# Kernel optimization log

Hardware: AMD Instinct MI355X
Metric: run time of the kernel (lower is better)

## Reference

```python
import math
import jax
import jax.numpy as jnp
from jax import lax

D_MODEL = 1024
BATCH = 32
SEQ = 2048
DEPTH = 1
DEC_BATCH = 8
DEC_SEQ = 16
PAST_LEN = 4096

CHUNK = 64
Q_BLOCK = 128
DIFF_HEADS = 8
DIFF_HEAD_DIM = 64
DIFF_V_DIM = 2 * DIFF_HEAD_DIM
MLA_HEADS = 16
MLA_NOPE_DIM = 64
MLA_ROPE_DIM = 32
MLA_V_DIM = 64
MLA_Q_LORA = 256
MLA_KV_LORA = 256
D_FF = 4 * D_MODEL
NUM_BUCKETS = 32
MAX_DISTANCE = 128
ROPE_THETA = 10000.0
EPS = 1e-6
NEG_INF = -1e30

DIFF_QK_W = DIFF_HEADS * 2 * DIFF_HEAD_DIM
DIFF_V_W = DIFF_HEADS * DIFF_V_DIM
IN_COLS = 2 * DIFF_QK_W + DIFF_V_W + MLA_Q_LORA + MLA_KV_LORA + MLA_ROPE_DIM + 2 * D_MODEL


def _in_splits():
    sizes = (DIFF_QK_W, DIFF_QK_W, DIFF_V_W, MLA_Q_LORA, MLA_KV_LORA, MLA_ROPE_DIM, D_MODEL, D_MODEL)
    out, acc = [], 0
    for s in sizes[:-1]:
        acc += s
        out.append(acc)
    return tuple(out)


def _rmsnorm(x, g):
    xf = x.astype(jnp.float32)
    y = xf * lax.rsqrt(jnp.mean(xf * xf, axis=-1, keepdims=True) + EPS) * g.astype(jnp.float32)
    return y.astype(x.dtype)


def _rope(x, pos):
    r = x.shape[-1]
    half = r // 2
    inv = jnp.power(ROPE_THETA, -jnp.arange(half, dtype=jnp.float32) * 2.0 / r)
    ang = pos.astype(jnp.float32)[:, None] * inv[None, :]
    ang = ang.reshape((ang.shape[0],) + (1,) * (x.ndim - 3) + (half,))
    cos, sin = jnp.cos(ang), jnp.sin(ang)
    xf = x.astype(jnp.float32)
    x1, x2 = xf[..., :half], xf[..., half:]
    return jnp.concatenate([x1 * cos - x2 * sin, x2 * cos + x1 * sin], axis=-1).astype(x.dtype)


def _t5_bias(q_pos, k_pos, table):
    rel = k_pos[None, :] - q_pos[:, None]
    half = NUM_BUCKETS // 2
    max_exact = half // 2
    n = jnp.abs(rel)
    nf = jnp.maximum(n, max_exact).astype(jnp.float32)
    large = max_exact + (jnp.log(nf / max_exact) / math.log(MAX_DISTANCE / max_exact)
                         * (half - max_exact)).astype(jnp.int32)
    large = jnp.minimum(large, half - 1)
    bucket = jnp.where(rel > 0, half, 0) + jnp.where(n < max_exact, n, large)
    return jnp.transpose(table[bucket].astype(jnp.float32), (2, 0, 1))


def _chunk_mask(q_pos, k_pos):
    return (k_pos // CHUNK)[None, :] <= (q_pos // CHUNK)[:, None]


def _sweep_queries(fn, qs, q_pos):
    t = q_pos.shape[0]
    if t <= Q_BLOCK:
        return fn(*qs, q_pos)
    nb = t // Q_BLOCK

    def to_blocks(a):
        return jnp.moveaxis(a.reshape((a.shape[0], nb, Q_BLOCK) + a.shape[2:]), 1, 0)

    out = lax.map(lambda args: fn(*args[0], args[1]),
                  (tuple(to_blocks(a) for a in qs), q_pos.reshape(nb, Q_BLOCK)))
    out = jnp.moveaxis(out, 0, 1)
    return out.reshape((out.shape[0], t) + out.shape[3:])


def _diff_attention(q, k_all, v_all, q_pos, k_pos, rel_bias, lam, subln, lambda_init):
    b, kl = k_all.shape[0], k_all.shape[1]
    k = k_all.reshape(b, kl, DIFF_HEADS, 2, DIFF_HEAD_DIM)
    scale = DIFF_HEAD_DIM ** -0.5

    def block(qb, qp):
        s = jnp.einsum('bqhnd,bkhnd->bnhqk', qb, k).astype(jnp.float32) * scale
        s = s + _t5_bias(qp, k_pos, rel_bias)[None, None]
        s = jnp.where(_chunk_mask(qp, k_pos)[None, None, None], s, NEG_INF)
        p = jax.nn.softmax(s, axis=-1)
        a = (p[:, 0] - lam * p[:, 1]).astype(v_all.dtype)
        return jnp.einsum('bhqk,bkhe->bqhe', a, v_all)

    o = _sweep_queries(block, (q,), q_pos)
    return _rmsnorm(o, subln) * (1.0 - lambda_init)


def _mla_attention(q_lat, q_rope, ckv_all, kr_all, q_pos, k_pos):
    scale = (MLA_NOPE_DIM + MLA_ROPE_DIM) ** -0.5

    def block(ql, qr, qp):
        s = (jnp.einsum('bqhc,bkc->bhqk', ql, ckv_all)
             + jnp.einsum('bqhr,bkr->bhqk', qr, kr_all)).astype(jnp.float32) * scale
        s = jnp.where(_chunk_mask(qp, k_pos)[None, None], s, NEG_INF)
        p = jax.nn.softmax(s, axis=-1).astype(ckv_all.dtype)
        return jnp.einsum('bhqk,bkc->bqhc', p, ckv_all)

    return _sweep_queries(block, (q_lat, q_rope), q_pos)


def _layer(x, q_pos, k_pos, past, layer_idx, rel_bias, norm_mix, w_in, lam_q1, lam_k1, lam_q2, lam_k2,
           diff_subln, mla_q_norm, mla_w_uq, mla_kv_norm, mla_w_uk, mla_w_uv, w_o_diff, w_o_mla, w_out,
           norm_mlp, w_up, w_down):
    b, t, _ = x.shape
    h = _rmsnorm(x, norm_mix)
    z = jnp.einsum('btd,dc->btc', h, w_in)
    q_d, k_d, v_d, c_q, c_kv, k_r, g_d, g_m = jnp.split(z, _in_splits(), axis=-1)

    k_new = k_d.reshape(b, t, DIFF_HEADS, 2 * DIFF_HEAD_DIM)
    v_new = v_d.reshape(b, t, DIFF_HEADS, DIFF_V_DIM)
    ckv_new = _rmsnorm(c_kv, mla_kv_norm)
    kr_new = _rope(k_r, q_pos)
    if past is None:
        k_all, v_all, ckv_all, kr_all = k_new, v_new, ckv_new, kr_new
    else:
        k_all = jnp.concatenate([past[0], k_new], axis=1)
        v_all = jnp.concatenate([past[1], v_new], axis=1)
        ckv_all = jnp.concatenate([past[2], ckv_new], axis=1)
        kr_all = jnp.concatenate([past[3], kr_new], axis=1)

    lambda_init = 0.8 - 0.6 * math.exp(-0.3 * layer_idx)
    lam = (jnp.exp(jnp.sum(lam_q1.astype(jnp.float32) * lam_k1.astype(jnp.float32)))
           - jnp.exp(jnp.sum(lam_q2.astype(jnp.float32) * lam_k2.astype(jnp.float32))) + lambda_init)
    q = q_d.reshape(b, t, DIFF_HEADS, 2, DIFF_HEAD_DIM)
    diff_out = _diff_attention(q, k_all, v_all, q_pos, k_pos, rel_bias, lam, diff_subln, lambda_init)

    cq = _rmsnorm(c_q, mla_q_norm)
    qm = jnp.einsum('btc,chd->bthd', cq, mla_w_uq)
    q_nope, q_rope = qm[..., :MLA_NOPE_DIM], _rope(qm[..., MLA_NOPE_DIM:], q_pos)
    q_lat = jnp.einsum('bthd,chd->bthc', q_nope, mla_w_uk)
    o_lat = _mla_attention(q_lat, q_rope, ckv_all, kr_all, q_pos, k_pos)
    mla_out = jnp.einsum('bthc,chd->bthd', o_lat, mla_w_uv)

    o_d = jnp.einsum('bthe,hed->btd', diff_out, w_o_diff)
    o_m = jnp.einsum('bthe,hed->btd', mla_out, w_o_mla)
    merged = jax.nn.sigmoid(g_d) * o_d + jax.nn.sigmoid(g_m) * o_m
    x = x + jnp.einsum('btd,de->bte', merged, w_out)

    u = jax.nn.relu(jnp.einsum('btd,df->btf', _rmsnorm(x, norm_mlp), w_up))
    x = x + jnp.einsum('btf,fd->btd', u * u, w_down)
    return x, (k_new, v_new, ckv_new, kr_new)


def setup_inputs(seed: int = 0) -> dict:
    key = jax.random.key(seed)
    ks = jax.random.split(key, 32)

    def nrm(k, shape, scale):
        return jax.random.normal(k, shape, dtype=jnp.float32) * scale

    def gain(k, shape):
        return 1.0 + nrm(k, shape, 0.05)

    L = DEPTH
    return {
        'x_prompt': nrm(ks[0], (BATCH, SEQ, D_MODEL), 1.0),
        'x_sample': nrm(ks[1], (DEC_BATCH, DEC_SEQ, D_MODEL), 1.0),
        'cache_diff_k': nrm(ks[2], (L, DEC_BATCH, PAST_LEN, DIFF_HEADS, 2 * DIFF_HEAD_DIM), 1.0),
        'cache_diff_v': nrm(ks[3], (L, DEC_BATCH, PAST_LEN, DIFF_HEADS, DIFF_V_DIM), 1.0),
        'cache_mla_ckv': nrm(ks[4], (L, DEC_BATCH, PAST_LEN, MLA_KV_LORA), 1.0),
        'cache_mla_krope': nrm(ks[5], (L, DEC_BATCH, PAST_LEN, MLA_ROPE_DIM), 1.0),
        'rel_bias': nrm(ks[6], (NUM_BUCKETS, DIFF_HEADS), 0.5),
        'norm_mix': gain(ks[7], (L, D_MODEL)),
        'w_in': nrm(ks[8], (L, D_MODEL, IN_COLS), D_MODEL ** -0.5),
        'lam_q1': nrm(ks[9], (L, DIFF_HEAD_DIM), 0.1),
        'lam_k1': nrm(ks[10], (L, DIFF_HEAD_DIM), 0.1),
        'lam_q2': nrm(ks[11], (L, DIFF_HEAD_DIM), 0.1),
        'lam_k2': nrm(ks[12], (L, DIFF_HEAD_DIM), 0.1),
        'diff_subln': gain(ks[13], (L, DIFF_V_DIM)),
        'mla_q_norm': gain(ks[14], (L, MLA_Q_LORA)),
        'mla_w_uq': nrm(ks[15], (L, MLA_Q_LORA, MLA_HEADS, MLA_NOPE_DIM + MLA_ROPE_DIM), MLA_Q_LORA ** -0.5),
        'mla_kv_norm': gain(ks[16], (L, MLA_KV_LORA)),
        'mla_w_uk': nrm(ks[17], (L, MLA_KV_LORA, MLA_HEADS, MLA_NOPE_DIM), MLA_KV_LORA ** -0.5),
        'mla_w_uv': nrm(ks[18], (L, MLA_KV_LORA, MLA_HEADS, MLA_V_DIM), MLA_KV_LORA ** -0.5),
        'w_o_diff': nrm(ks[19], (L, DIFF_HEADS, DIFF_V_DIM, D_MODEL), DIFF_V_W ** -0.5),
        'w_o_mla': nrm(ks[20], (L, MLA_HEADS, MLA_V_DIM, D_MODEL), (MLA_HEADS * MLA_V_DIM) ** -0.5),
        'w_out': nrm(ks[21], (L, D_MODEL, D_MODEL), D_MODEL ** -0.5),
        'norm_mlp': gain(ks[22], (L, D_MODEL)),
        'w_up': nrm(ks[23], (L, D_MODEL, D_FF), D_MODEL ** -0.5),
        'w_down': nrm(ks[24], (L, D_FF, D_MODEL), D_FF ** -0.5),
        'norm_final': gain(ks[25], (D_MODEL,)),
    }


def reference(x_prompt, x_sample, cache_diff_k, cache_diff_v, cache_mla_ckv, cache_mla_krope, rel_bias,
              norm_mix, w_in, lam_q1, lam_k1, lam_q2, lam_k2, diff_subln, mla_q_norm, mla_w_uq, mla_kv_norm,
              mla_w_uk, mla_w_uv, w_o_diff, w_o_mla, w_out, norm_mlp, w_up, w_down, norm_final):
    past_len = cache_diff_k.shape[2]
    pos_p = jnp.arange(x_prompt.shape[1], dtype=jnp.int32)
    pos_s = past_len + jnp.arange(x_sample.shape[1], dtype=jnp.int32)
    kpos_s = jnp.arange(past_len + x_sample.shape[1], dtype=jnp.int32)

    xp, xs = x_prompt, x_sample
    rows_p, rows_s = [], []
    for l in range(DEPTH):
        lw = (norm_mix[l], w_in[l], lam_q1[l], lam_k1[l], lam_q2[l], lam_k2[l], diff_subln[l], mla_q_norm[l],
              mla_w_uq[l], mla_kv_norm[l], mla_w_uk[l], mla_w_uv[l], w_o_diff[l], w_o_mla[l], w_out[l],
              norm_mlp[l], w_up[l], w_down[l])
        xp, rp = _layer(xp, pos_p, pos_p, None, l, rel_bias, *lw)
        past = (cache_diff_k[l], cache_diff_v[l], cache_mla_ckv[l], cache_mla_krope[l])
        xs, rs = _layer(xs, pos_s, kpos_s, past, l, rel_bias, *lw)
        rows_p.append(rp)
        rows_s.append(rs)

    y_prompt = _rmsnorm(xp, norm_final)
    y_sample = _rmsnorm(xs, norm_final)
    new_diff_k_prompt = jnp.stack([r[0] for r in rows_p])
    new_diff_v_prompt = jnp.stack([r[1] for r in rows_p])
    new_mla_ckv_prompt = jnp.stack([r[2] for r in rows_p])
    new_mla_krope_prompt = jnp.stack([r[3] for r in rows_p])
    new_diff_k_sample = jnp.stack([r[0] for r in rows_s])
    new_diff_v_sample = jnp.stack([r[1] for r in rows_s])
    new_mla_ckv_sample = jnp.stack([r[2] for r in rows_s])
    new_mla_krope_sample = jnp.stack([r[3] for r in rows_s])
    return (y_prompt, y_sample, new_diff_k_prompt, new_diff_v_prompt, new_mla_ckv_prompt, new_mla_krope_prompt,
            new_diff_k_sample, new_diff_v_sample, new_mla_ckv_sample, new_mla_krope_sample)
```

## Files before the change

### kernel.hip

```cpp
#include <hip/hip_runtime.h>
#include <hip/hip_cooperative_groups.h>
#include <cstdio>
#include <cstdint>
namespace cg = cooperative_groups;
namespace pg8 {
#define PG8_LAS __attribute__((address_space(3)))
typedef unsigned short bf16_t;
typedef short bf16x8 __attribute__((ext_vector_type(8)));
typedef float f32x4 __attribute__((ext_vector_type(4)));
typedef unsigned u32x4 __attribute__((ext_vector_type(4)));
constexpr int BM = 256, BK = 64, HALF = 128, HTB = HALF * BK * 2  , STAGE_BYTES = 8 * HTB, NXCD = 8, WGM = 8;

__host__ __device__ __forceinline__ int lds_byte(int r, int c) { const int st = (r >> 4) * 2 + (c >> 5), rr = r & 15, cc = c & 31, ob = rr * 64 + cc * 2; return st * 1024 + (ob ^ (((ob >> 9) & 1) << 5)); }
__host__ __device__ __forceinline__ void stage_rc(int b, int& R, int& C) { const int st = b / 1024, sb = b % 1024, swz = sb ^ (((sb >> 9) & 1) << 5); R = (st >> 1) * 16 + swz / 64; C = (st & 1) * 32 + (swz % 64) / 2; }
__host__ __device__ __forceinline__ int perm32(int rho) { const int n = rho >> 4, i = rho & 15; return 8 * (i >> 2) + 4 * n + (i & 3); }

struct Unit { int pm, pn; };
struct Gemm { const bf16_t* A; const bf16_t* Bt; int M, N, K; };

struct StaticOrder {
    int nM, nN, nwg, G, c;
    __host__ __device__ void init(int M, int N, int G_, int c_) { nM = M / BM; nN = N / BM; nwg = nM * nN; G = G_; c = c_; }
    __host__ __device__ bool next(int i, Unit& u) const {
        const long L = (long)i * G + c; if (L >= nwg) return false;
        int wgid = (int)L; { const int q = nwg / NXCD, r = nwg % NXCD, xcd = wgid % NXCD, off = wgid / NXCD; wgid = (xcd < r ? xcd * (q + 1) : r * (q + 1) + (xcd - r) * q) + off; }
        const int nig = WGM * nN, gid = wgid / nig, fm = gid * WGM, gsz = (nM - fm) < WGM ? (nM - fm) : WGM;
        u.pm = fm + ((wgid % nig) % gsz); u.pn = (wgid % nig) / gsz; return true;
    }
    __device__ __forceinline__ void a_ready(const Unit&) const {}
    __device__ __forceinline__ void done(const Unit&) const {}
};

__device__ __forceinline__ unsigned cvt_pk_bf16(float lo, float hi) { unsigned r; asm volatile("v_cvt_pk_bf16_f32 %0, %1, %2" : "=v"(r) : "v"(lo), "v"(hi)); return r; }
typedef float f32x2 __attribute__((ext_vector_type(2)));
template <class Epi, class Sched, bool ALIGN_EPI = false, bool SP2 = false>
__device__ __forceinline__ void gemm_phase(PG8_LAS unsigned char* lds, const Gemm g, const Sched& S, const Epi& E, const int tid_in) {
    int tid_ = tid_in; asm volatile("" : "+v"(tid_));
    const int tid = tid_, wid = __builtin_amdgcn_readfirstlane(tid >> 6), lane = tid & 63, wr = wid >> 2, wc = wid & 3, fr = lane & 15, fq = lane >> 4;
    const int K = g.K, nt = K / BK;
    unsigned voffA[2], voffB[2];
#pragma unroll
    for (int i = 0; i < 2; ++i) { int R, C; stage_rc(tid * 16 + i * 8192, R, C); const int Rb = Epi::PERM ? ((R & ~31) + perm32(R & 31)) : R;
        voffA[i] = (unsigned)(R * K + C) * 2u; voffB[i] = (unsigned)(Rb * K + C) * 2u; }
    const size_t kstep = (size_t)(BK * 2);
    const size_t hstep = (size_t)HALF * K * 2;
    const size_t tstep = 2 * hstep;
    const unsigned ldsw = (unsigned)wid * 1024u;
    const int aoff = lds_byte(wr * 64 + fr, fq * 8), boff = lds_byte(wc * 32 + fr, fq * 8);
#define PG8_SA(b, h) (((b) * 2 + (h)) * HTB)
#define PG8_SB(b, h) ((4 + (b) * 2 + (h)) * HTB)
#define PG8_STAGE(bufoff, gbase, voff) do { _Pragma("unroll") for (int _i = 0; _i < 2; ++_i) \
        __builtin_amdgcn_global_load_lds((const unsigned*)((const char*)(gbase) + (voff)[_i]), (PG8_LAS unsigned*)(lds + (bufoff) + ldsw + _i * 8192), 16, 0, 0); } while (0)
#define PG8_LDA(dst, b, h) do { _Pragma("unroll") for (int m = 0; m < 4; ++m) _Pragma("unroll") for (int k = 0; k < 2; ++k) dst[m][k] = *(const PG8_LAS bf16x8*)(lds + PG8_SA(b, h) + aoff + m * 2048 + k * 1024); } while (0)
#define PG8_LDB(dst, b, h) do { _Pragma("unroll") for (int n = 0; n < 2; ++n) _Pragma("unroll") for (int k = 0; k < 2; ++k) dst[n][k] = *(const PG8_LAS bf16x8*)(lds + PG8_SB(b, h) + boff + n * 2048 + k * 1024); } while (0)
#define PG8_MMA(ai, bj, At, Bt) do { __builtin_amdgcn_s_setprio(1); _Pragma("unroll") for (int m = 0; m < 4; ++m) _Pragma("unroll") for (int n = 0; n < 2; ++n) _Pragma("unroll") for (int k = 0; k < 2; ++k) \
        acc[ai][bj][m][n] = __builtin_amdgcn_mfma_f32_16x16x32_bf16(Bt[n][k], At[m][k], acc[ai][bj][m][n], 0, 0, 0); __builtin_amdgcn_s_setprio(0); } while (0)
#define PG8_WAIT_V(n) asm volatile("s_waitcnt vmcnt(" #n ")" ::: "memory")
#define PG8_WAIT_L(n) asm volatile("s_waitcnt lgkmcnt(" #n ")" ::: "memory")
#define PG8_BAR __builtin_amdgcn_s_barrier()
#define PG8_SCHED __builtin_amdgcn_sched_barrier(0)
    Unit cur, nxt; int ui = 0;
    if (!S.next(0, cur)) return;
    f32x4 acc[2][2][4][2];
#pragma unroll
    for (int a = 0; a < 2; ++a)
#pragma unroll
        for (int b = 0; b < 2; ++b)
#pragma unroll
            for (int m = 0; m < 4; ++m)
#pragma unroll
                for (int n = 0; n < 2; ++n) acc[a][b][m][n] = (f32x4){0.f, 0.f, 0.f, 0.f};
    bf16x8 At[4][2], B0[2][2], B1[2][2];
    const char* cA = (const char*)g.A + (size_t)cur.pm * tstep; const char* cB = (const char*)g.Bt + (size_t)cur.pn * tstep;
    S.a_ready(cur);
    if constexpr (SP2) {
        PG8_STAGE(PG8_SB(0, 0), cB, voffB); PG8_STAGE(PG8_SB(0, 1), cB + hstep, voffB); PG8_STAGE(PG8_SA(0, 0), cA, voffA); PG8_STAGE(PG8_SA(0, 1), cA + hstep, voffA);
        if (wr == 1) PG8_BAR;
        PG8_WAIT_V(2); PG8_BAR;
        PG8_STAGE(PG8_SB(1, 0), cB + kstep, voffB); PG8_STAGE(PG8_SA(1, 0), cA + kstep, voffA); PG8_STAGE(PG8_SB(1, 1), cB + hstep + kstep, voffB);
        PG8_WAIT_V(6); PG8_BAR;
    } else {
        PG8_STAGE(PG8_SB(0, 0), cB, voffB); PG8_STAGE(PG8_SA(0, 0), cA, voffA); PG8_STAGE(PG8_SB(0, 1), cB + hstep, voffB); PG8_STAGE(PG8_SA(0, 1), cA + hstep, voffA);
        if (wr == 1) PG8_BAR;
        PG8_WAIT_V(4); PG8_BAR;
        PG8_STAGE(PG8_SB(1, 0), cB + kstep, voffB); PG8_STAGE(PG8_SA(1, 0), cA + kstep, voffA); PG8_STAGE(PG8_SB(1, 1), cB + hstep + kstep, voffB);
        PG8_WAIT_V(6); PG8_BAR;
    }
    for (;;) {
        const bool has_next = S.next(ui + 1, nxt);
        const char* nA = has_next ? (const char*)g.A + (size_t)nxt.pm * tstep : cA; const char* nB = has_next ? (const char*)g.Bt + (size_t)nxt.pn * tstep : cB;
        for (int t = 0; t < nt; t += 2) {
            const bool last = (t == nt - 2);
            const char* a1 = cA + (size_t)(t + 1) * kstep;
            const char* a2 = last ? nA : cA + (size_t)(t + 2) * kstep; const char* b2 = last ? nB : cB + (size_t)(t + 2) * kstep;
            const char* a3 = a2 + kstep; const char* b3 = b2 + kstep;
            if (last && has_next) S.a_ready(nxt);
            if constexpr (SP2) {
            PG8_LDB(B0, 0, 0); PG8_LDB(B1, 0, 1); PG8_SCHED; PG8_LDA(At, 0, 0); PG8_STAGE(PG8_SA(1, 1), a1 + hstep, voffA);
// ... 195 lines not shown
        }
    }
};
struct EpiKV {
    static constexpr bool PERM = true, AFTER_DRAIN = false;
    bf16 *KN, *VM;
    __device__ __forceinline__ void operator()(AccRef acc, const pg8::Unit& u, int wr, int wc, int fr, int fq) const {
        const int t = u.pn; bf16* O = t < 4 ? KN : VM; const int c0 = (t & 3) * 256;
        EPI_LOOP_P( st_bf8(O + rw * 1024 + c0 + cl, v0, v1); )
    }
};
struct EpiM1 {
    static constexpr bool PERM = true, AFTER_DRAIN = false;
    const bf16* Gt; bf16* MG;
    __device__ __forceinline__ void operator()(AccRef acc, const pg8::Unit& u, int wr, int wc, int fr, int fq) const {
        const int c0 = u.pn * 256;
        EPI_LOOP_P( f32x4 g0, g1; ld_bf8(Gt + rw * 1024 + c0 + cl, g0, g1); st_bf8(MG + rw * 1024 + c0 + cl, g0 * v0, g1 * v1); )
    }
};
struct EpiM2 {
    static constexpr bool PERM = true, AFTER_DRAIN = false;
    const bf16* Gt; bf16* MG;
    __device__ __forceinline__ void operator()(AccRef acc, const pg8::Unit& u, int wr, int wc, int fr, int fq) const {
        const int c0 = u.pn * 256;
        EPI_LOOP_P( f32x4 g0, g1, o0, o1; ld_bf8(Gt + rw * 1024 + c0 + cl, g0, g1); ld_bf8(MG + rw * 1024 + c0 + cl, o0, o1); st_bf8(MG + rw * 1024 + c0 + cl, o0 + g0 * v0, o1 + g1 * v1); )
    }
};
struct EpiOut {
    static constexpr bool PERM = true, AFTER_DRAIN = false;
    const float* x; float* y; int nvalid;
    __device__ __forceinline__ void operator()(AccRef acc, const pg8::Unit& u, int wr, int wc, int fr, int fq) const {
        const int c0 = u.pn * 256;
        EPI_LOOP_P( if (row < nvalid) { const float* xb = x + rw * 1024 + c0 + cl; float* o = y + rw * 1024 + c0 + cl; const f32x4 b0 = *(const f32x4*)xb, b1 = *(const f32x4*)(xb + 4); *(f32x4*)o = b0 + v0; *(f32x4*)(o + 4) = b1 + v1; } )
    }
};
struct EpiUp {
    static constexpr bool PERM = true, AFTER_DRAIN = false;
    bf16* U;
    __device__ __forceinline__ void operator()(AccRef acc, const pg8::Unit& u, int wr, int wc, int fr, int fq) const {
        const int c0 = u.pn * 256;
        EPI_LOOP_P( f32x4 r0, r1; r0[0] = fmaxf(v0[0], 0.f); r0[1] = fmaxf(v0[1], 0.f); r0[2] = fmaxf(v0[2], 0.f); r0[3] = fmaxf(v0[3], 0.f); r1[0] = fmaxf(v1[0], 0.f); r1[1] = fmaxf(v1[1], 0.f); r1[2] = fmaxf(v1[2], 0.f); r1[3] = fmaxf(v1[3], 0.f);
                    st_bf8(U + rw * 4096 + c0 + cl, r0 * r0, r1 * r1); )
    }
};
struct EpiDown {
    static constexpr bool PERM = true, AFTER_DRAIN = false;
    float* y; int nvalid;
    __device__ __forceinline__ void operator()(AccRef acc, const pg8::Unit& u, int wr, int wc, int fr, int fq) const {
        const int c0 = u.pn * 256;
        EPI_LOOP_P( if (row < nvalid) { float* p = y + rw * 1024 + c0 + cl; const f32x4 b0 = *(const f32x4*)p, b1 = *(const f32x4*)(p + 4); *(f32x4*)p = b0 + v0; *(f32x4*)(p + 4) = b1 + v1; } )
    }
};

template <class Epi>
__device__ __forceinline__ void run_gemm(LAS unsigned char* lds, const bf16* A, const bf16* Bt, int M, int N, int K, const Epi& E, const int tid_in) {
    int Kr = K; asm volatile("" : "+s"(Kr));
    pg8::Gemm g{A, Bt, M, N, Kr}; pg8::StaticOrder S; S.init(M, N, (int)gridDim.x, (int)blockIdx.x);
    pg8::gemm_phase<Epi, pg8::StaticOrder, true, true>(lds, g, S, E, tid_in);
}

__device__ __forceinline__ void rms_rows_bf16(const float* src, bf16* dst, const float* gain, int nvalid, int ntotal, int gw, int ngw, int lane) {
    for (int r = gw; r < ntotal; r += ngw) {
        u32x2* o8 = (u32x2*)(dst + (size_t)r * 1024) + lane;
        if (r >= nvalid) {
#pragma unroll
            for (int j = 0; j < 4; ++j) o8[64 * j] = (u32x2){0u, 0u};
            continue;
        }
        const f32x4* xr = (const f32x4*)(src + (size_t)r * 1024) + lane;
        f32x4 v[4]; float s = 0.f;
#pragma unroll
        for (int j = 0; j < 4; ++j) { v[j] = xr[64 * j]; s += (v[j][0] * v[j][0] + v[j][1] * v[j][1]) + (v[j][2] * v[j][2] + v[j][3] * v[j][3]); }
        const float rs = 1.0f / sqrtf(wave_sum(s) * (1.f / 1024.f) + EPSN);
#pragma unroll
        for (int j = 0; j < 4; ++j) { const f32x4 g = ((const f32x4*)gain)[lane + 64 * j]; const f32x4 o = v[j] * rs * g; o8[64 * j] = (u32x2){pk2(o[0], o[1]), pk2(o[2], o[3])}; }
    }
}
__device__ __forceinline__ void rms_rows_f32_inplace(float* y, const float* gain, int nvalid, int gw, int ngw, int lane) {
    for (int r = gw; r < nvalid; r += ngw) {
        f32x4* xr = (f32x4*)(y + (size_t)r * 1024) + lane;
        f32x4 v[4]; float s = 0.f;
#pragma unroll
        for (int j = 0; j < 4; ++j) { v[j] = xr[64 * j]; s += (v[j][0] * v[j][0] + v[j][1] * v[j][1]) + (v[j][2] * v[j][2] + v[j][3] * v[j][3]); }
        const float rs = 1.0f / sqrtf(wave_sum(s) * (1.f / 1024.f) + EPSN);
#pragma unroll
        for (int j = 0; j < 4; ++j) { const f32x4 g = ((const f32x4*)gain)[lane + 64 * j]; xr[64 * j] = v[j] * rs * g; }
    }
}
__device__ __forceinline__ void phase_small(const Grp& G, const float* gq, const float* gkv, const float* rope, int gw, int ngw, int lane) {
    const int ntotal = G.ntiles * 256;
    for (int r = gw; r < ntotal; r += ngw) {
        const float* z = G.ZS + (size_t)r * 768;
        const f32x4 cq = ((const f32x4*)z)[lane], ck = ((const f32x4*)(z + 256))[lane];
        const float s1 = wave_sum((cq[0] * cq[0] + cq[1] * cq[1]) + (cq[2] * cq[2] + cq[3] * cq[3]));
        const float s2 = wave_sum((ck[0] * ck[0] + ck[1] * ck[1]) + (ck[2] * ck[2] + ck[3] * ck[3]));
        const float r1 = 1.0f / sqrtf(s1 * (1.f / 256.f) + EPSN), r2 = 1.0f / sqrtf(s2 * (1.f / 256.f) + EPSN);
        const f32x4 o1 = cq * r1 * ((const f32x4*)gq)[lane], o2 = ck * r2 * ((const f32x4*)gkv)[lane];
        ((u32x2*)(G.CQ + (size_t)r * 256))[lane] = (u32x2){pk2(o1[0], o1[1]), pk2(o1[2], o1[3])};
        ((u32x2*)(G.CKV + (size_t)r * 256))[lane] = (u32x2){pk2(o2[0], o2[1]), pk2(o2[2], o2[3])};
        if (r < G.nvalid) ((f32x4*)(G.ockv + (size_t)r * 256))[lane] = o2;
        if (lane < 16) {
            const int pos = G.sample ? (PAST + (r & (ST - 1))) : (r & (TS - 1));
            const float x1 = z[512 + lane], x2 = z[512 + 16 + lane];
            const f32x2 cs = *(const f32x2*)(rope + (size_t)pos * 32 + 2 * lane);
            const float a = x1 * cs[0] - x2 * cs[1], b = x2 * cs[0] + x1 * cs[1];
            G.KR[(size_t)r * 32 + lane] = (bf16)f2bf(a); G.KR[(size_t)r * 32 + 16 + lane] = (bf16)f2bf(b);
            if (r < G.nvalid) { G.okr[(size_t)r * 32 + lane] = a; G.okr[(size_t)r * 32 + 16 + lane] = b; }
        }
    }
}

__device__ __forceinline__ void tr_item(const float* W, int K, int N, bf16* WT, int k0, int n0, int drow0, LAS float* scr, int lane) {
#pragma unroll 8
    for (int i = 0; i < 32; ++i) { const int kk = 2 * i + (lane >> 5); scr[kk * 33 + (lane & 31)] = W[(size_t)(k0 + kk) * N + n0 + (lane & 31)]; }
    asm volatile("s_waitcnt lgkmcnt(0)" ::: "memory");
    const int c = lane & 7;
#pragma unroll
    for (int j = 0; j < 4; ++j) { const int n = (lane >> 3) + 8 * j; const LAS float* s = scr + (8 * c) * 33 + n;
        u32x4 o; o.x = pk2(s[0 * 33], s[1 * 33]); o.y = pk2(s[2 * 33], s[3 * 33]); o.z = pk2(s[4 * 33], s[5 * 33]); o.w = pk2(s[6 * 33], s[7 * 33]);
        *(u32x4*)(WT + (size_t)(drow0 + n) * K + k0 + 8 * c) = o; }
    asm volatile("s_waitcnt lgkmcnt(0)" ::: "memory");
}
__device__ __forceinline__ int map_in(int n0) {
    if (n0 < 3616) return n0;
    if (n0 < 4640) return n0 - 3616 + 3840;
    return n0 - 4640 + 4864;
}
__device__ __forceinline__ int map_uq(int n0) { const int hh = n0 / 96, d0 = n0 % 96; return d0 < 64 ? hh * 64 + d0 : 1024 + hh * 32 + (d0 - 64); }
__device__ __forceinline__ void cvt8(const float* src, bf16* dst, size_t n8, size_t gt, size_t ngt) {
    for (size_t i = gt; i < n8; i += ngt) { const f32x4 a = ((const f32x4*)src)[2 * i], b = ((const f32x4*)src)[2 * i + 1];
        ((u32x4*)dst)[i] = (u32x4){pk2(a[0], a[1]), pk2(a[2], a[3]), pk2(b[0], b[1]), pk2(b[2], b[3])}; }
}
__device__ __forceinline__ void phase_prologue(const Args& a, LAS unsigned char* lds, int gw, int ngw, int lane, int wave) {
    unsigned char* ws = a.ws;
    LAS float* scr = (LAS float*)(lds + wave * 16384);
    constexpr int I_IN = 16 * 177, I_UQ = 4 * 48, I_UK = 4 * 32, I_UV = 4 * 32, I_O = 16 * 32, I_UP = 16 * 128, I_DN = 64 * 32;
    constexpr int NITEMS = I_IN + I_UQ + I_UK + I_UV + 3 * I_O + I_UP + I_DN;
    for (int it = gw; it < NITEMS; it += ngw) {
        int r = it;
// ... 292 lines not shown
#pragma unroll
            for (int i = 0; i < 8; ++i) { const int idx = lane + 64 * i; t[i] = *(const u32x4*)(vA + (size_t)(idx >> 3) * 1024 + (idx & 7) * 8); }
#pragma unroll
            for (int i = 0; i < 8; ++i) { const int idx = lane + 64 * i; *(LAS u32x4*)(wt + KB + (idx >> 3) * PV + (idx & 7) * 16) = t[i]; } }
        const int kb = 64 * j;
        const int mode = DIFF ? ((j <= 61) ? 1 : 2) : 0;
        attn_tile<DQK, DV, DIFF>(st, wt, wt + KB, mode, tab, kb - (PAST + q), nkeys, j == j0, wsf, lane);
    }
    const float lt = xsum32(st.l);
    if (hi == 0) { PM[wu * 32 + q] = st.m; PL[wu * 32 + q] = lt; }
#pragma unroll
    for (int db = 0; db < NDB; ++db)
#pragma unroll
        for (int r = 0; r < 16; ++r) PO[((size_t)wu * 32 + crow(r, hi)) * DV + db * 32 + q] = st.o[db][r];
}

__device__ __forceinline__ void phase_combine(const Grp& G, const float* POd, const float* POm, const float* PM, const float* PL, float lam, const float* subln, int gw, int ngw, int lane) {
    for (int it = gw; it < SB * 8 * ST + SB * 16 * ST; it += ngw) {
        if (it < SB * 8 * ST) {
            const int qq = it & 15, h = (it >> 4) & 7, b = it >> 7;
            float val[2] = {0.f, 0.f};
#pragma unroll
            for (int n = 0; n < 2; ++n) {
                const int wu0 = ((b * 8 + h) * 2 + n) * NSPLIT;
                float M = -1e30f;
#pragma unroll
                for (int s = 0; s < NSPLIT; ++s) M = fmaxf(M, PM[(wu0 + s) * 32 + qq]);
                float L = 0.f, a0 = 0.f, a1 = 0.f;
#pragma unroll
                for (int s = 0; s < NSPLIT; ++s) { const float w = __builtin_amdgcn_exp2f(PM[(wu0 + s) * 32 + qq] - M); L += PL[(wu0 + s) * 32 + qq] * w;
                    const float* po = POd + ((size_t)(wu0 + s) * 32 + qq) * 128; a0 += po[lane] * w; a1 += po[lane + 64] * w; }
                const float sc = (n == 0 ? 1.f : -lam) / L;
                val[0] += a0 * sc; val[1] += a1 * sc;
            }
            const float ss = wave_sum(val[0] * val[0] + val[1] * val[1]);
            const float rs = 0.8f / sqrtf(ss * (1.f / 128.f) + EPSN);
            bf16* o = G.DO + (size_t)(b * ST + qq) * 1024 + h * 128;
            o[lane] = (bf16)f2bf(val[0] * rs * subln[lane]); o[lane + 64] = (bf16)f2bf(val[1] * rs * subln[lane + 64]);
        } else {
            const int i2 = it - SB * 8 * ST; const int qq = i2 & 15, h = (i2 >> 4) & 15, b = i2 >> 8;
            const int wu0 = 512 + (b * 16 + h) * NSPLIT;
            float M = -1e30f;
#pragma unroll
            for (int s = 0; s < NSPLIT; ++s) M = fmaxf(M, PM[(wu0 + s) * 32 + qq]);
            float L = 0.f, a0 = 0.f;
#pragma unroll
            for (int s = 0; s < NSPLIT; ++s) { const float w = __builtin_amdgcn_exp2f(PM[(wu0 + s) * 32 + qq] - M); L += PL[(wu0 + s) * 32 + qq] * w;
                a0 += POm[((size_t)(wu0 - 512 + s) * 32 + qq) * 64 + lane] * w; }
            G.MO[(size_t)(b * ST + qq) * 1024 + h * 64 + lane] = (bf16)f2bf(a0 / L);
        }
    }
}

__device__ __forceinline__ void phase_attention(const Args& a, const Grp& G, LAS unsigned char* lds, const int tid_in) {
    int tid_ = tid_in; asm volatile("" : "+v"(tid_));
    const int tid = tid_, lane = tid & 63, wid = __builtin_amdgcn_readfirstlane(tid >> 6);
    const float* tabg = (const float*)(a.ws + WS_TAB);
    for (int i = tid; i < 8 * 192; i += 512) ((LAS float*)(lds + AL_TAB))[i] = tabg[i];
    const float lam = tabg[1536];
    const float* subln = a.in[13];
    __syncthreads();
    if (G.sample) {
        if (wid < 4) {
            constexpr int TBD = 64 * (64 * 2 + 16) + 64 * (128 * 2 + 64);
            LAS unsigned char* wt = lds + AL_TILE + wid * TBD;
            LAS float* wsf = (LAS float*)(lds + AL_WSF) + wid * 64;
            const LAS float* tab0 = (const LAS float*)(lds + AL_TAB);
            const unsigned char* cb = a.ws + WS_PROMPT;
            for (int wu = (int)blockIdx.x * 4 + wid; wu < 1024; wu += (int)gridDim.x * 4) {
                const int s = wu & 3; const int j0 = s == 0 ? 0 : 17 + 16 * (s - 1), j1 = 17 + 16 * s;
                if (wu < 512) {
#if ATTMASK & 1
 const int n = (wu >> 2) & 1, h = (wu >> 3) & 7, b = wu >> 6;
                    attn_unit_wave<true>(G, cb, b, h, n, j0, j1, wu, (float*)(a.ws + WS_PO_D), (float*)(a.ws + WS_PM), (float*)(a.ws + WS_PL), wt, wsf, tab0, tid);
#endif
                } else {
#if ATTMASK & 2
 const int i2 = wu - 512; const int h = (i2 >> 2) & 15, b = i2 >> 6;
                    attn_unit_wave<false>(G, cb, b, h, 0, j0, j1, wu, (float*)(a.ws + WS_PO_M) - (size_t)512 * 32 * 64, (float*)(a.ws + WS_PM), (float*)(a.ws + WS_PL), wt, wsf, tab0, tid);
#endif
                }
            }
        }
    } else {
        const int Gn = (int)gridDim.x, bx = (int)blockIdx.x;
        const int vcu = (Gn % 8 == 0) ? (bx % 8) * (Gn / 8) + bx / 8 : bx;
        for (int v = vcu; v < 256; v += Gn) {
            const int p = v & 3;
#if ATTMASK & 4
            for (int r = 0; r < GBATCH * 8 / 64; ++r) { const int bh = r * 64 + (v >> 2), b = bh >> 3, h = bh & 7;
                for (int n = 0; n < 2; ++n)
                    for (int i = 0; i < 2; ++i) attn_unit_coop<true>(G, b, h, i ? p : 7 - p, n, lds, tid_in); }
#endif
#if ATTMASK & 8
            for (int r = 0; r < GBATCH * 16 / 64; ++r) { const int bh = r * 64 + (v >> 2), b = bh >> 4, h = bh & 15;
                for (int i = 0; i < 2; ++i) attn_unit_coop<false>(G, b, h, i ? p : 7 - p, 0, lds, tid_in); }
#endif
        }
    }
}

constexpr int LDS_BYTES = 147456;
#ifndef PHMASK
#define PHMASK 0xffff
#endif

#define XB_TMO      128
#define XB_XCNT(j)  (256  + 64 * (j))
#define XB_XSUB(j)  (1280 + 64 * (j))
#define XB_XGEN(j)  (2304 + 64 * (j))
#define XB_TOP      3328
#define XB_TOPGEN   3392
#define XCD_BAR_WORDS 3456
#define XB_SPIN_CAP (1u << 18)

__device__ __forceinline__ unsigned xb_ld(unsigned* p)              { return __hip_atomic_load(p, __ATOMIC_RELAXED, __HIP_MEMORY_SCOPE_AGENT); }
__device__ __forceinline__ unsigned xb_add(unsigned* p, unsigned v) { return __hip_atomic_fetch_add(p, v, __ATOMIC_RELAXED, __HIP_MEMORY_SCOPE_AGENT); }
__device__ __forceinline__ unsigned xb_xcc_id() { return (unsigned)__builtin_amdgcn_s_getreg((3 << 11) | 20) & 0xFu; }
#define XB_SPIN(cond, bar) do { unsigned _sp = 0; while (cond) { __builtin_amdgcn_s_sleep(1); \
    if ((++_sp & 255u) == 0u) { if (xb_ld(&(bar)[XB_TMO])) break; if (_sp > XB_SPIN_CAP) { atomicAdd(&(bar)[XB_TMO], 1u); break; } } } } while (0)

struct XcdBarrier {
    unsigned* bar; unsigned x;
    volatile LAS unsigned* st;
};

__device__ __forceinline__ XcdBarrier xcd_barrier_post(unsigned* bar, volatile LAS unsigned* st) {
    XcdBarrier b; b.bar = bar; b.x = xb_xcc_id(); b.st = st;
    if (threadIdx.x == 0) (void)xb_add(&bar[XB_XCNT(b.x)], 1u);
    return b;
}
__device__ __forceinline__ void xcd_barrier_complete(unsigned* bar, unsigned x, unsigned& nloc, unsigned& nx) {
    const unsigned G = gridDim.x * gridDim.y * gridDim.z;
    unsigned sum, cnt, mine, sp = 0u;
    for (;;) {
        sum = 0u; cnt = 0u; mine = 0u;
#pragma unroll
        for (unsigned j = 0; j < 16; ++j) { const unsigned c = xb_ld(&bar[XB_XCNT(j)]); sum += c; cnt += (c > 0u) ? 1u : 0u; mine = (j == x) ? c : mine; }
        if (sum == G) break;
        __builtin_amdgcn_s_sleep(1);
        if ((++sp & 255u) == 0u) { if (xb_ld(&bar[XB_TMO])) break; if (sp > XB_SPIN_CAP) { atomicAdd(&bar[XB_TMO], 1u); break; } }
    }
    nloc = mine > 0u ? mine : 1u; nx = cnt > 0u ? cnt : 1u;
}

__device__ __forceinline__ void xcd_barrier(const XcdBarrier& b, const bool is_t0) {
    asm volatile("s_waitcnt vmcnt(0)" ::: "memory");
    __syncthreads();
    if (is_t0) {
        unsigned* bar = b.bar;
        __builtin_amdgcn_s_waitcnt(0);
        unsigned nloc = b.st[0], nx = b.st[1];
        if (nloc == 0u) { xcd_barrier_complete(bar, b.x, nloc, nx); b.st[0] = nloc; b.st[1] = nx; }
        const unsigned old = xb_add(&bar[XB_XSUB(b.x)], 1u);
        const unsigned gen = old / nloc;
        if (old + 1u == (gen + 1u) * nloc) {
            __builtin_amdgcn_fence(__ATOMIC_RELEASE, "agent");
            asm volatile("s_waitcnt vmcnt(0)" ::: "memory");
            const unsigned og = xb_add(&bar[XB_TOP], 1u);
            const unsigned tg = og / nx;
            if (og + 1u == (tg + 1u) * nx) xb_add(&bar[XB_TOPGEN], 1u);
            else XB_SPIN(xb_ld(&bar[XB_TOPGEN]) == tg, bar);
            __builtin_amdgcn_fence(__ATOMIC_ACQUIRE, "agent");
            xb_add(&bar[XB_XGEN(b.x)], 1u);
            asm volatile("s_waitcnt vmcnt(0)" ::: "memory");
        } else {
            XB_SPIN(xb_ld(&bar[XB_XGEN(b.x)]) == gen, bar);
            __builtin_amdgcn_fence(__ATOMIC_ACQUIRE, "agent");
            asm volatile("s_waitcnt vmcnt(0)" ::: "memory");
        }
    }
    __syncthreads();
}

constexpr size_t WS_BAR = 786432;
constexpr int LDS_BARST = 131072 + 512;
constexpr int LDS_PTAB = 131072;
__device__ __forceinline__ const void* lds_ptr(LAS const unsigned long long* pt, int i) {
    const unsigned long long v = pt[i];
    const unsigned lo = __builtin_amdgcn_readfirstlane((unsigned)v), hi = __builtin_amdgcn_readfirstlane((unsigned)(v >> 32));
    return (const void*)(const __attribute__((address_space(1))) void*)(((unsigned long long)hi << 32) | lo);
}
__device__ __forceinline__ Args load_args(LAS unsigned char* lds) {
    int z = 0; asm volatile("" : "+s"(z));
    LAS const unsigned long long* pt = (LAS const unsigned long long*)(lds + LDS_PTAB + z);
    Args a;
#pragma unroll
    for (int i = 0; i < 26; ++i) a.in[i] = (const float*)lds_ptr(pt, i);
    a.out = (float*)lds_ptr(pt, 26); a.ws = (unsigned char*)lds_ptr(pt, 27); a.pad0 = 0; a.pad1 = 0;
    return a;
}
__global__ void __launch_bounds__(512, 2) fwd_megakernel(Args ka) {
    extern __shared__ __attribute__((aligned(16))) unsigned char lds_raw[];
    LAS unsigned char* lds = (LAS unsigned char*)lds_raw;
    cg::grid_group grid = cg::this_grid();
    if (threadIdx.x == 0) {
        LAS unsigned long long* pt = (LAS unsigned long long*)(lds + LDS_PTAB);
#pragma unroll
        for (int i = 0; i < 26; ++i) pt[i] = (unsigned long long)ka.in[i];
        pt[26] = (unsigned long long)ka.out; pt[27] = (unsigned long long)ka.ws;
    }
    if (threadIdx.x == 0) { ((LAS unsigned*)(lds + LDS_BARST))[0] = 0u; ((LAS unsigned*)(lds + LDS_BARST))[1] = 0u; }
    __syncthreads();
    const int s_wave = __builtin_amdgcn_readfirstlane((int)threadIdx.x >> 6);
    (void)xcd_barrier_post((unsigned*)(ka.ws + WS_BAR), (volatile LAS unsigned*)(lds + LDS_BARST));
#if PHMASK & 1
    { const int tid = threadIdx.x, lane = tid & 63, wave = __builtin_amdgcn_readfirstlane(tid >> 6); const Args a = load_args(lds);
      phase_prologue(a, lds, (int)blockIdx.x * 8 + wave, (int)gridDim.x * 8, lane, wave); }
#endif
    grid.sync();

#define GBAR() do { int z_ = 0; asm volatile("" : "+s"(z_)); XcdBarrier b_; b_.bar = (unsigned*)((unsigned char*)lds_ptr((LAS const unsigned long long*)(lds + LDS_PTAB + z_), 27) + WS_BAR); \
    b_.x = xb_xcc_id(); b_.st = (volatile LAS unsigned*)(lds + LDS_BARST + z_); xcd_barrier(b_, s_wave == 0 && __builtin_amdgcn_mbcnt_hi(~0u, __builtin_amdgcn_mbcnt_lo(~0u, (unsigned)z_)) == 0u); } while (0)
#define PH_BEGIN int w_ = s_wave, g_ = g; asm volatile("" : "+s"(w_), "+s"(g_)); int zz_ = 0; asm volatile("" : "+s"(zz_)); int lane_ = (int)__builtin_amdgcn_mbcnt_hi(~0u, __builtin_amdgcn_mbcnt_lo(~0u, (unsigned)zz_)); asm volatile("" : "+v"(lane_)); const int lane = lane_, wave = w_, tid_ = w_ * 64 + lane; (void)tid_; \
    const int gw = (int)blockIdx.x * 8 + wave, ngw = (int)gridDim.x * 8; const Args a = load_args(lds); unsigned char* ws = a.ws; const float* rope = (const float*)(ws + WS_ROPE); (void)rope; const Grp G = make_grp(a, g_); const int M = G.ntiles * 256; (void)lane; (void)gw; (void)ngw; (void)M;
#pragma unroll 1
    for (int g = 0; g < NGRP; ++g) {
        { PH_BEGIN rms_rows_bf16(G.x, G.XN, a.in[7], G.nvalid, M, gw, ngw, lane); }
        GBAR();
#if PHMASK & 2
        { PH_BEGIN EpiIn E{G.QD, G.KD, G.VD, G.GD, G.GM, G.ZS, G.okd, G.ovd, G.nvalid, 0.125f * LOG2E};
          run_gemm(lds, G.XN, (const bf16*)(ws + WS_WIN), M, NIN, 1024, E, tid_); }
#endif
        GBAR();
        { PH_BEGIN phase_small(G, a.in[14], a.in[16], rope, gw, ngw, lane); }
        GBAR();
#if PHMASK & 4
        { PH_BEGIN EpiQ E{G.QN, G.QR, rope, G.sample, 0.10206207261596575f * LOG2E};
          run_gemm(lds, G.CQ, (const bf16*)(ws + WS_WUQ), M, 1536, 256, E, tid_); }
#endif
#if PHMASK & 8
        { PH_BEGIN EpiKV E{G.KN, G.VM};
          run_gemm(lds, G.CKV, (const bf16*)(ws + WS_WUKV), M, 2048, 256, E, tid_); }
        if (g == 0) { PH_BEGIN EpiKV E{(bf16*)(ws + WS_PROMPT + C_KNC), (bf16*)(ws + WS_PROMPT + C_VMC)};
          run_gemm(lds, (const bf16*)(ws + WS_PROMPT + C_CKVC), (const bf16*)(ws + WS_WUKV), CACHE_ROWS, 2048, 256, E, tid_); }
#endif
        GBAR();
#if PHMASK & 16
        { PH_BEGIN phase_attention(a, G, lds, tid_); }
#endif
        GBAR();
        if (g != 0) {
            { PH_BEGIN phase_diffmix(G, ((const float*)(ws + WS_TAB))[1536], a.in[13], gw, ngw, lane); }
            GBAR();
        }
        if (g == 0) {
            { PH_BEGIN phase_combine(G, (const float*)(ws + WS_PO_D), (const float*)(ws + WS_PO_M), (const float*)(ws + WS_PM), (const float*)(ws + WS_PL), ((const float*)(ws + WS_TAB))[1536], a.in[13], gw, ngw, lane); }
            GBAR();
        }
#if PHMASK & 32
        { PH_BEGIN EpiM1 E{G.GD, G.XN}; run_gemm(lds, G.DO, (const bf16*)(ws + WS_WOD), M, 1024, 1024, E, tid_); }
        { PH_BEGIN EpiM2 E{G.GM, G.XN}; run_gemm(lds, G.MO, (const bf16*)(ws + WS_WOM), M, 1024, 1024, E, tid_); }
#endif
        GBAR();
#if PHMASK & 64
        { PH_BEGIN EpiOut E{G.x, G.y, G.nvalid}; run_gemm(lds, G.XN, (const bf16*)(ws + WS_WOUT), M, 1024, 1024, E, tid_); }
#endif
        GBAR();
        { PH_BEGIN rms_rows_bf16(G.y, G.XN, a.in[22], G.nvalid, M, gw, ngw, lane); }
        GBAR();
#if PHMASK & 128
        { PH_BEGIN EpiUp E{G.U}; run_gemm(lds, G.XN, (const bf16*)(ws + WS_WUP), M, 4096, 1024, E, tid_); }
#endif
        GBAR();
#if PHMASK & 256
        { PH_BEGIN EpiDown E{G.y, G.nvalid}; run_gemm(lds, G.U, (const bf16*)(ws + WS_WDN), M, 1024, 4096, E, tid_); }
#endif
        GBAR();
        { PH_BEGIN rms_rows_f32_inplace(G.y, a.in[25], G.nvalid, gw, ngw, lane); }
    }
}

extern "C" void kernel_launch(void* const* d_in, const int* in_sizes, int n_in, void* d_out, int out_size, void* d_ws, size_t ws_size, hipStream_t stream) {
    static int grid = 0;
    if (grid == 0) {
        if (n_in != 26 || ws_size < WS_NEED) { fprintf(stderr, "kernel_launch: need 26 inputs and %zu bytes of workspace; got %d, %zu\n", (size_t)WS_NEED, n_in, ws_size); grid = -1; return; }
        int dev = 0, cus = 0, per_cu = 0;
        if (hipGetDevice(&dev) != hipSuccess || hipDeviceGetAttribute(&cus, hipDeviceAttributeMultiprocessorCount, dev) != hipSuccess) { grid = -1; return; }
        if (hipFuncSetAttribute((const void*)fwd_megakernel, hipFuncAttributeMaxDynamicSharedMemorySize, LDS_BYTES) != hipSuccess) { fprintf(stderr, "kernel_launch: hipFuncSetAttribute failed\n"); grid = -1; return; }
        if (hipOccupancyMaxActiveBlocksPerMultiprocessor(&per_cu, (const void*)fwd_megakernel, 512, LDS_BYTES) != hipSuccess || per_cu < 1) { fprintf(stderr, "kernel_launch: occupancy query says %d\n", per_cu); per_cu = 1; }
        (void)hipGetLastError();
        grid = cus;
    }
    if (grid < 0) return;
    if (hipMemsetAsync((char*)d_ws + WS_BAR, 0, 16384, stream) != hipSuccess) { fprintf(stderr, "kernel_launch: memset failed\n"); return; }
    Args a{};
    for (int i = 0; i < 26; ++i) a.in[i] = (const float*)d_in[i];
    a.out = (float*)d_out; a.ws = (unsigned char*)d_ws;
    void* args[] = {&a};
    hipError_t e = hipLaunchCooperativeKernel((const void*)fwd_megakernel, dim3(grid), dim3(512), args, LDS_BYTES, stream);
    if (e != hipSuccess) fprintf(stderr, "kernel_launch: cooperative launch failed: %s (grid %d)\n", hipGetErrorString(e), grid);
}
```

Measured before the change: 4.766 ms.

## Split-K down projection with atomics, fuse diffmix into attention, batch RMS rows

For the small decode group the down-projection GEMM becomes an 8-way split-K with fp32 atomic adds into the residual. Each split gets a rotated block start so more workgroups have work. The separate diffmix phase and its grid barrier are removed by doing lambda mixing and the sub-RMSNorm inside the attention loop, right after each head's blocks finish. The RMS norm helpers now cache the gain and process two rows per wave, and the initial grid.sync becomes an XCD barrier unless a magic pad value is set. Atomics add contention and make the summation order nondeterministic.

```diff
diff --git a/kernel.hip b/kernel.hip
--- a/kernel.hip
+++ b/kernel.hip
@@ -16,7 +16,7 @@
 __host__ __device__ __forceinline__ int perm32(int rho) { const int n = rho >> 4, i = rho & 15; return 8 * (i >> 2) + 4 * n + (i & 3); }
 
 struct Unit { int pm, pn; };
-struct Gemm { const bf16_t* A; const bf16_t* Bt; int M, N, K; };
+struct Gemm { const bf16_t* A; const bf16_t* Bt; int M, N, K, ld; };
 
 struct StaticOrder {
     int nM, nN, nwg, G, c;
@@ -37,13 +37,13 @@
 __device__ __forceinline__ void gemm_phase(PG8_LAS unsigned char* lds, const Gemm g, const Sched& S, const Epi& E, const int tid_in) {
     int tid_ = tid_in; asm volatile("" : "+v"(tid_));
     const int tid = tid_, wid = __builtin_amdgcn_readfirstlane(tid >> 6), lane = tid & 63, wr = wid >> 2, wc = wid & 3, fr = lane & 15, fq = lane >> 4;
-    const int K = g.K, nt = K / BK;
+    const int K = g.K, nt = K / BK, LD = g.ld;
     unsigned voffA[2], voffB[2];
 #pragma unroll
     for (int i = 0; i < 2; ++i) { int R, C; stage_rc(tid * 16 + i * 8192, R, C); const int Rb = Epi::PERM ? ((R & ~31) + perm32(R & 31)) : R;
-        voffA[i] = (unsigned)(R * K + C) * 2u; voffB[i] = (unsigned)(Rb * K + C) * 2u; }
+        voffA[i] = (unsigned)(R * LD + C) * 2u; voffB[i] = (unsigned)(Rb * LD + C) * 2u; }
     const size_t kstep = (size_t)(BK * 2);
-    const size_t hstep = (size_t)HALF * K * 2;
+    const size_t hstep = (size_t)HALF * LD * 2;
     const size_t tstep = 2 * hstep;
     const unsigned ldsw = (unsigned)wid * 1024u;
     const int aoff = lds_byte(wr * 64 + fr, fq * 8), boff = lds_byte(wc * 32 + fr, fq * 8);
@@ -345,39 +345,64 @@
     }
 };
 
+struct EpiDownAtomic {
+    static constexpr bool PERM = true, AFTER_DRAIN = false;
+    float* y; int nvalid;
+    __device__ __forceinline__ void operator()(AccRef acc, const pg8::Unit& u, int wr, int wc, int fr, int fq) const {
+        const int c0 = u.pn * 256;
+        EPI_LOOP_P( if (row < nvalid) { float* p = y + rw * 1024 + c0 + cl;
+            _Pragma("unroll") for (int e = 0; e < 4; ++e) { atomicAdd(p + e, v0[e]); atomicAdd(p + 4 + e, v1[e]); } } )
+    }
+};
+
 template <class Epi>
-__device__ __forceinline__ void run_gemm(LAS unsigned char* lds, const bf16* A, const bf16* Bt, int M, int N, int K, const Epi& E, const int tid_in) {
+__device__ __forceinline__ void run_gemm(LAS unsigned char* lds, const bf16* A, const bf16* Bt, int M, int N, int K, const Epi& E, const int tid_in, const int ld = 0, const int cshift = 0) {
     int Kr = K; asm volatile("" : "+s"(Kr));
-    pg8::Gemm g{A, Bt, M, N, Kr}; pg8::StaticOrder S; S.init(M, N, (int)gridDim.x, (int)blockIdx.x);
+    const int Gn = (int)gridDim.x; int c = (int)blockIdx.x - cshift; if (c < 0) c += Gn;
+    pg8::Gemm g{A, Bt, M, N, Kr, ld ? ld : Kr}; pg8::StaticOrder S; S.init(M, N, Gn, c);
     pg8::gemm_phase<Epi, pg8::StaticOrder, true, true>(lds, g, S, E, tid_in);
 }
 
 __device__ __forceinline__ void rms_rows_bf16(const float* src, bf16* dst, const float* gain, int nvalid, int ntotal, int gw, int ngw, int lane) {
-    for (int r = gw; r < ntotal; r += ngw) {
-        u32x2* o8 = (u32x2*)(dst + (size_t)r * 1024) + lane;
-        if (r >= nvalid) {
-#pragma unroll
-            for (int j = 0; j < 4; ++j) o8[64 * j] = (u32x2){0u, 0u};
-            continue;
-        }
-        const f32x4* xr = (const f32x4*)(src + (size_t)r * 1024) + lane;
-        f32x4 v[4]; float s = 0.f;
-#pragma unroll
-        for (int j = 0; j < 4; ++j) { v[j] = xr[64 * j]; s += (v[j][0] * v[j][0] + v[j][1] * v[j][1]) + (v[j][2] * v[j][2] + v[j][3] * v[j][3]); }
-        const float rs = 1.0f / sqrtf(wave_sum(s) * (1.f / 1024.f) + EPSN);
-#pragma unroll
-        for (int j = 0; j < 4; ++j) { const f32x4 g = ((const f32x4*)gain)[lane + 64 * j]; const f32x4 o = v[j] * rs * g; o8[64 * j] = (u32x2){pk2(o[0], o[1]), pk2(o[2], o[3])}; }
+    f32x4 g[4];
+#pragma unroll
+    for (int j = 0; j < 4; ++j) g[j] = ((const f32x4*)gain)[lane + 64 * j];
+    for (int r0 = 2 * gw; r0 < ntotal; r0 += 2 * ngw) {
+        f32x4 v[2][4];
+#pragma unroll
+        for (int k = 0; k < 2; ++k) { const int r = r0 + k; const f32x4* xr = (const f32x4*)(src + (size_t)(r < nvalid ? r : 0) * 1024) + lane;
+#pragma unroll
+            for (int j = 0; j < 4; ++j) v[k][j] = xr[64 * j]; }
+#pragma unroll
+        for (int k = 0; k < 2; ++k) { const int r = r0 + k; if (r >= ntotal) continue;
+            u32x2* o8 = (u32x2*)(dst + (size_t)r * 1024) + lane;
+            float s = 0.f;
+#pragma unroll
+            for (int j = 0; j < 4; ++j) s += (v[k][j][0] * v[k][j][0] + v[k][j][1] * v[k][j][1]) + (v[k][j][2] * v[k][j][2] + v[k][j][3] * v[k][j][3]);
+            const float rs = (r < nvalid) ? 1.0f / sqrtf(wave_sum(s) * (1.f / 1024.f) + EPSN) : 0.f;
+#pragma unroll
+            for (int j = 0; j < 4; ++j) { const f32x4 o = v[k][j] * rs * g[j]; o8[64 * j] = (u32x2){pk2(o[0], o[1]), pk2(o[2], o[3])}; } }
     }
 }
 __device__ __forceinline__ void rms_rows_f32_inplace(float* y, const float* gain, int nvalid, int gw, int ngw, int lane) {
-    for (int r = gw; r < nvalid; r += ngw) {
-        f32x4* xr = (f32x4*)(y + (size_t)r * 1024) + lane;
-        f32x4 v[4]; float s = 0.f;
-#pragma unroll
-        for (int j = 0; j < 4; ++j) { v[j] = xr[64 * j]; s += (v[j][0] * v[j][0] + v[j][1] * v[j][1]) + (v[j][2] * v[j][2] + v[j][3] * v[j][3]); }
-        const float rs = 1.0f / sqrtf(wave_sum(s) * (1.f / 1024.f) + EPSN);
-#pragma unroll
-        for (int j = 0; j < 4; ++j) { const f32x4 g = ((const f32x4*)gain)[lane + 64 * j]; xr[64 * j] = v[j] * rs * g; }
+    f32x4 g[4];
+#pragma unroll
+    for (int j = 0; j < 4; ++j) g[j] = ((const f32x4*)gain)[lane + 64 * j];
+    for (int r0 = 2 * gw; r0 < nvalid; r0 += 2 * ngw) {
+        f32x4 v[2][4];
+#pragma unroll
+        for (int k = 0; k < 2; ++k) { const int r = r0 + k; f32x4* xr = (f32x4*)(y + (size_t)(r < nvalid ? r : r0) * 1024) + lane;
+#pragma unroll
+            for (int j = 0; j < 4; ++j) v[k][j] = xr[64 * j]; }
+#pragma unroll
+        for (int k = 0; k < 2; ++k) { const int r = r0 + k; if (r >= nvalid) continue;
+            f32x4* xr = (f32x4*)(y + (size_t)r * 1024) + lane;
+            float s = 0.f;
+#pragma unroll
+            for (int j = 0; j < 4; ++j) s += (v[k][j][0] * v[k][j][0] + v[k][j][1] * v[k][j][1]) + (v[k][j][2] * v[k][j][2] + v[k][j][3] * v[k][j][3]);
+            const float rs = 1.0f / sqrtf(wave_sum(s) * (1.f / 1024.f) + EPSN);
+#pragma unroll
+            for (int j = 0; j < 4; ++j) xr[64 * j] = v[k][j] * rs * g[j]; }
     }
 }
 __device__ __forceinline__ void phase_small(const Grp& G, const float* gq, const float* gkv, const float* rope, int gw, int ngw, int lane) {
@@ -776,6 +801,21 @@
     }
 }
 
+__device__ __forceinline__ void diffmix_block(const Grp& G, int b, int h, int qb, float lam, const float* subln, int tid) {
+    const int lane = tid & 63, wid = tid >> 6;
+    const float g0 = subln[2 * lane] * 0.8f, g1 = subln[2 * lane + 1] * 0.8f;
+    const size_t row0 = (size_t)b * TS + qb * 256 + wid * 32;
+#pragma unroll 4
+    for (int r = 0; r < 32; ++r) {
+        unsigned* p1 = (unsigned*)(G.DO + (row0 + r) * 1024 + h * 128) + lane; const unsigned* p2 = (const unsigned*)(G.XN + (row0 + r) * 1024 + h * 128) + lane;
+        const unsigned a = *p1, c = *p2;
+        const float v0 = bflo(a) - lam * bflo(c), v1 = bfhi(a) - lam * bfhi(c);
+        const float ss = wave_sum(v0 * v0 + v1 * v1);
+        const float rs = 1.0f / sqrtf(ss * (1.f / 128.f) + EPSN);
+        *p1 = pk2(v0 * rs * g0, v1 * rs * g1);
+    }
+}
+
 __device__ __forceinline__ void phase_attention(const Args& a, const Grp& G, LAS unsigned char* lds, const int tid_in) {
     int tid_ = tid_in; asm volatile("" : "+v"(tid_));
     const int tid = tid_, lane = tid & 63, wid = __builtin_amdgcn_readfirstlane(tid >> 6);
@@ -814,7 +854,10 @@
 #if ATTMASK & 4
             for (int r = 0; r < GBATCH * 8 / 64; ++r) { const int bh = r * 64 + (v >> 2), b = bh >> 3, h = bh & 7;
                 for (int n = 0; n < 2; ++n)
-                    for (int i = 0; i < 2; ++i) attn_unit_coop<true>(G, b, h, i ? p : 7 - p, n, lds, tid_in); }
+                    for (int i = 0; i < 2; ++i) attn_unit_coop<true>(G, b, h, i ? p : 7 - p, n, lds, tid_in);
+                asm volatile("s_waitcnt vmcnt(0)" ::: "memory"); __syncthreads();
+                int t2 = tid_in; asm volatile("" : "+v"(t2));
+                diffmix_block(G, b, h, 7 - p, lam, subln, t2); diffmix_block(G, b, h, p, lam, subln, t2); }
 #endif
 #if ATTMASK & 8
             for (int r = 0; r < GBATCH * 16 / 64; ++r) { const int bh = r * 64 + (v >> 2), b = bh >> 4, h = bh & 15;
@@ -914,6 +957,10 @@
     a.out = (float*)lds_ptr(pt, 26); a.ws = (unsigned char*)lds_ptr(pt, 27); a.pad0 = 0; a.pad1 = 0;
     return a;
 }
+#define GBAR() do { int z_ = 0; asm volatile("" : "+s"(z_)); XcdBarrier b_; b_.bar = (unsigned*)((unsigned char*)lds_ptr((LAS const unsigned long long*)(lds + LDS_PTAB + z_), 27) + WS_BAR); \
+    b_.x = xb_xcc_id(); b_.st = (volatile LAS unsigned*)(lds + LDS_BARST + z_); xcd_barrier(b_, s_wave == 0 && __builtin_amdgcn_mbcnt_hi(~0u, __builtin_amdgcn_mbcnt_lo(~0u, (unsigned)z_)) == 0u); } while (0)
+#define PH_BEGIN int w_ = s_wave, g_ = g; asm volatile("" : "+s"(w_), "+s"(g_)); int zz_ = 0; asm volatile("" : "+s"(zz_)); int lane_ = (int)__builtin_amdgcn_mbcnt_hi(~0u, __builtin_amdgcn_mbcnt_lo(~0u, (unsigned)zz_)); asm volatile("" : "+v"(lane_)); const int lane = lane_, wave = w_, tid_ = w_ * 64 + lane; (void)tid_; \
+    const int gw = (int)blockIdx.x * 8 + wave, ngw = (int)gridDim.x * 8; const Args a = load_args(lds); unsigned char* ws = a.ws; const float* rope = (const float*)(ws + WS_ROPE); (void)rope; const Grp G = make_grp(a, g_); const int M = G.ntiles * 256; (void)lane; (void)gw; (void)ngw; (void)M;
 __global__ void __launch_bounds__(512, 2) fwd_megakernel(Args ka) {
     extern __shared__ __attribute__((aligned(16))) unsigned char lds_raw[];
     LAS unsigned char* lds = (LAS unsigned char*)lds_raw;
@@ -932,12 +979,9 @@
     { const int tid = threadIdx.x, lane = tid & 63, wave = __builtin_amdgcn_readfirstlane(tid >> 6); const Args a = load_args(lds);
       phase_prologue(a, lds, (int)blockIdx.x * 8 + wave, (int)gridDim.x * 8, lane, wave); }
 #endif
-    grid.sync();
-
-#define GBAR() do { int z_ = 0; asm volatile("" : "+s"(z_)); XcdBarrier b_; b_.bar = (unsigned*)((unsigned char*)lds_ptr((LAS const unsigned long long*)(lds + LDS_PTAB + z_), 27) + WS_BAR); \
-    b_.x = xb_xcc_id(); b_.st = (volatile LAS unsigned*)(lds + LDS_BARST + z_); xcd_barrier(b_, s_wave == 0 && __builtin_amdgcn_mbcnt_hi(~0u, __builtin_amdgcn_mbcnt_lo(~0u, (unsigned)z_)) == 0u); } while (0)
-#define PH_BEGIN int w_ = s_wave, g_ = g; asm volatile("" : "+s"(w_), "+s"(g_)); int zz_ = 0; asm volatile("" : "+s"(zz_)); int lane_ = (int)__builtin_amdgcn_mbcnt_hi(~0u, __builtin_amdgcn_mbcnt_lo(~0u, (unsigned)zz_)); asm volatile("" : "+v"(lane_)); const int lane = lane_, wave = w_, tid_ = w_ * 64 + lane; (void)tid_; \
-    const int gw = (int)blockIdx.x * 8 + wave, ngw = (int)gridDim.x * 8; const Args a = load_args(lds); unsigned char* ws = a.ws; const float* rope = (const float*)(ws + WS_ROPE); (void)rope; const Grp G = make_grp(a, g_); const int M = G.ntiles * 256; (void)lane; (void)gw; (void)ngw; (void)M;
+    if (ka.pad0 == 0x5a17) grid.sync();
+    { const int g = 0; (void)g; GBAR(); }
+
 #pragma unroll 1
     for (int g = 0; g < NGRP; ++g) {
         { PH_BEGIN rms_rows_bf16(G.x, G.XN, a.in[7], G.nvalid, M, gw, ngw, lane); }
@@ -964,10 +1008,6 @@
         { PH_BEGIN phase_attention(a, G, lds, tid_); }
 #endif
         GBAR();
-        if (g != 0) {
-            { PH_BEGIN phase_diffmix(G, ((const float*)(ws + WS_TAB))[1536], a.in[13], gw, ngw, lane); }
-            GBAR();
-        }
         if (g == 0) {
             { PH_BEGIN phase_combine(G, (const float*)(ws + WS_PO_D), (const float*)(ws + WS_PO_M), (const float*)(ws + WS_PM), (const float*)(ws + WS_PL), ((const float*)(ws + WS_TAB))[1536], a.in[13], gw, ngw, lane); }
             GBAR();
@@ -988,6 +1028,11 @@
 #endif
         GBAR();
 #if PHMASK & 256
+        if (g == 0) {
+#pragma unroll 1
+            for (int sk = 0; sk < 8; ++sk) { PH_BEGIN int s_ = sk; asm volatile("" : "+s"(s_)); EpiDownAtomic E{G.y, G.nvalid};
+                run_gemm(lds, G.U + s_ * 512, (const bf16*)(ws + WS_WDN) + s_ * 512, M, 1024, 512, E, tid_, 4096, 4 * s_); }
+        } else
         { PH_BEGIN EpiDown E{G.y, G.nvalid}; run_gemm(lds, G.U, (const bf16*)(ws + WS_WDN), M, 1024, 4096, E, tid_); }
 #endif
         GBAR();
```

Result: no change. 4.687 ms (-1.6%).
